# Kernel tuning notes

Measured on AMD Instinct MI355X. Metric: run time of the kernel, lower is better.

The kernel has to match this reference:

```python
import math
import jax, jax.numpy as jnp
from jax import lax

D_MODEL = 2048
BATCH = 2
SEQ = 16384
DEPTH = 4
DEC_BATCH = 8
DEC_SEQ = 4096

GDN_HEADS = 8
GDN_DK = 128
GDN_DV = 128
GDN_CONV = 3
GDN_CHUNK = 64
GDN_WIDTH = GDN_HEADS * GDN_DV
GDN_CONV_CH = 2 * GDN_HEADS * GDN_DK + GDN_HEADS * GDN_DV
SWA_HEADS = 8
SWA_KV_HEADS = 2
SWA_DH = 128
SWA_WINDOW = 128
SWA_BLOCK = 128
SWA_WIDTH = SWA_HEADS * SWA_DH
DIFF_HEADS = 8
DIFF_DH = 64
DIFF_DV = 2 * DIFF_DH
DIFF_WIDTH = DIFF_HEADS * DIFF_DV
DIFF_QBLOCK = 128
N_BRANCH = 3
BRANCH_WIDTH = GDN_WIDTH
NORM_EPS = 1e-6

IN_SIZES = (
    GDN_CONV_CH,
    GDN_WIDTH,
    2 * GDN_HEADS,
    2 * GDN_HEADS,
    SWA_HEADS * SWA_DH,
    2 * SWA_KV_HEADS * SWA_DH,
    SWA_WIDTH,
    2 * DIFF_HEADS * DIFF_DH,
    2 * DIFF_HEADS * DIFF_DH,
    DIFF_WIDTH,
    DIFF_WIDTH,
    N_BRANCH * D_MODEL,
)
IN_WIDTH = sum(IN_SIZES)


def rms_norm(x, gain):
    xf = x.astype(jnp.float32)
    y = xf * lax.rsqrt(jnp.mean(xf * xf, axis=-1, keepdims=True) + NORM_EPS)
    return (y * gain.astype(jnp.float32)).astype(x.dtype)


def l2_normalize(x):
    return x * lax.rsqrt(jnp.sum(x * x, axis=-1, keepdims=True) + NORM_EPS)


def alibi_slopes(n_heads):
    return jnp.asarray([2.0 ** (-8.0 * (h + 1) / n_heads) for h in range(n_heads)], jnp.float32)


def split_columns(a, sizes):
    idx, acc = [], 0
    for s in sizes[:-1]:
        acc += s
        idx.append(acc)
    return jnp.split(a, idx, axis=-1)


def centred_depthwise_conv(x, w):
    k = w.shape[0]
    pad = k // 2
    t = x.shape[1]
    xp = jnp.pad(x, ((0, 0), (pad, pad), (0, 0)))
    return sum(xp[:, j:j + t] * w[j] for j in range(k))


def gated_delta_chunked(q, k, v, g, beta):
    b, t, h, dk = q.shape
    dv = v.shape[-1]
    c = GDN_CHUNK
    n = t // c

    def chunks(a):
        return jnp.moveaxis(a.reshape((b, n, c, h) + a.shape[3:]), 3, 1)

    q, k, v, g, beta = chunks(q), chunks(k), chunks(v), chunks(g), chunks(beta)
    gc = jnp.cumsum(g, axis=-1)
    idx = jnp.arange(c)
    incl = idx[:, None] >= idx[None, :]
    strict = idx[:, None] > idx[None, :]
    decay = jnp.exp(jnp.where(incl, gc[..., :, None] - gc[..., None, :], -jnp.inf))
    kb = k * beta[..., None]
    low = jnp.einsum('bhncd,bhnsd->bhncs', kb, k) * decay * strict
    m = low + jnp.eye(c, dtype=jnp.float32)
    rhs = jnp.concatenate([v * beta[..., None], kb * jnp.exp(gc)[..., None]], axis=-1)
    sol = lax.linalg.triangular_solve(m, rhs, left_side=True, lower=True, unit_diagonal=True)
    u, w = sol[..., :dv], sol[..., dv:]
    qk = jnp.einsum('bhncd,bhnsd->bhncs', q, k) * decay
    q_dec = q * jnp.exp(gc)[..., None]
    g_last = gc[..., -1]
    k_dec = k * jnp.exp(g_last[..., None] - gc)[..., None]

    def step(s, xs):
        q_n, w_n, u_n, qk_n, k_n, gl_n = xs
        v_new = u_n - jnp.einsum('bhcd,bhde->bhce', w_n, s)
        o = jnp.einsum('bhcd,bhde->bhce', q_n, s) + jnp.einsum('bhcs,bhse->bhce', qk_n, v_new)
        s = s * jnp.exp(gl_n)[..., None, None] + jnp.einsum('bhcd,bhce->bhde', k_n, v_new)
        return s, o

    xs = tuple(jnp.moveaxis(a, 2, 0) for a in (q_dec, w, u, qk, k_dec, g_last))
    s0 = jnp.zeros((b, h, dk, dv), jnp.float32)
    _, o = lax.scan(step, s0, xs)
    o = jnp.moveaxis(o, 0, 2)
    return jnp.moveaxis(o, 1, 3).reshape(b, t, h, dv)


def gdn_mixer(qkv, z, beta_raw, a_raw, conv_w, a_log, dt_bias, norm_gain):
    b, t, _ = qkv.shape
    f32 = jnp.float32
    qkv = jax.nn.silu(centred_depthwise_conv(qkv, conv_w)).astype(f32)
    q, k, v = jnp.split(qkv, [GDN_HEADS * GDN_DK, 2 * GDN_HEADS * GDN_DK], axis=-1)
    q = l2_normalize(q.reshape(b, t, GDN_HEADS, GDN_DK)) * (GDN_DK ** -0.5)
    k = l2_normalize(k.reshape(b, t, GDN_HEADS, GDN_DK))
    v = v.reshape(b, t, GDN_HEADS, GDN_DV)
    beta = jax.nn.sigmoid(beta_raw.astype(f32)).reshape(b, t, 2, GDN_HEADS)
    g = -jnp.exp(a_log.astype(f32)) * jax.nn.softplus(a_raw.astype(f32).reshape(b, t, 2, GDN_HEADS) + dt_bias.astype(f32))
    o_fwd = gated_delta_chunked(q, k, v, g[:, :, 0], beta[:, :, 0])
    flip = lambda a: jnp.flip(a, axis=1)
    o_bwd = flip(gated_delta_chunked(flip(q), flip(k), flip(v), flip(g[:, :, 1]), flip(beta[:, :, 1])))
    o = rms_norm(o_fwd + o_bwd, norm_gain).astype(z.dtype)
    return o.reshape(b, t, GDN_WIDTH) * jax.nn.silu(z)


def swa_mixer(q, kv, z, q_gain, k_gain, sink):
    b, t, _ = q.shape
    h, kvh, dh, blk = SWA_HEADS, SWA_KV_HEADS, SWA_DH, SWA_BLOCK
    grp = h // kvh
    nb = t // blk
    q = rms_norm(q.reshape(b, t, h, dh), q_gain)
    k, v = jnp.split(kv, 2, axis=-1)
    k = rms_norm(k.reshape(b, t, kvh, dh), k_gain)
    v = v.reshape(b, t, kvh, dh)

    def neighbourhood(a):
        ap = jnp.pad(a, ((0, 0), (blk, blk), (0, 0), (0, 0)))
        parts = [ap[:, j * blk:j * blk + t].reshape(b, nb, blk, kvh, dh) for j in range(3)]
        return jnp.concatenate(parts, axis=2)

    kb, vb = neighbourhood(k), neighbourhood(v)
    qb = q.reshape(b, nb, blk, kvh, grp, dh)
    s = jnp.einsum('bnqkgd,bnskd->bnkgqs', qb, kb).astype(jnp.float32) * (dh ** -0.5)
    qi = jnp.arange(blk)
    si = jnp.arange(3 * blk)
    rel = si[None, :] - blk - qi[:, None]
    k_pos = jnp.arange(nb)[:, None] * blk - blk + si[None, :]
    valid = (jnp.abs(rel) <= SWA_WINDOW)[None] & ((k_pos >= 0) & (k_pos < t))[:, None, :]
    slopes = alibi_slopes(h).reshape(kvh, grp)
    s = s - slopes[:, :, None, None] * jnp.abs(rel).astype(jnp.float32)
    s = jnp.where(valid[:, None, None], s, -jnp.inf)
    sink_l = sink.astype(jnp.float32).reshape(kvh, grp)[:, :, None, None]
    mx = jnp.maximum(jnp.max(s, axis=-1, keepdims=True), sink_l)
    p = jnp.exp(s - mx)
    p = p / (jnp.sum(p, axis=-1, keepdims=True) + jnp.exp(sink_l - mx))
    o = jnp.einsum('bnkgqs,bnskd->bnqkgd', p.astype(v.dtype), vb)
    return o.reshape(b, t, SWA_WIDTH) * jax.nn.silu(z)


def diff_mixer(q, k, v, z, q_gain, k_gain, lam, norm_gain, lambda_init):
    b, t, _ = q.shape
    h, d, qbk = DIFF_HEADS, DIFF_DH, DIFF_QBLOCK
    nq = t // qbk
    q = rms_norm(q.reshape(b, t, h, 2, d), q_gain)
    k = rms_norm(k.reshape(b, t, h, 2, d), k_gain)
    v = v.reshape(b, t, h, DIFF_DV)
    lf = lam.astype(jnp.float32)
    lmbda = jnp.exp(jnp.sum(lf[0] * lf[1])) - jnp.exp(jnp.sum(lf[2] * lf[3])) + lambda_init
    slopes = alibi_slopes(h)
    k_pos = jnp.arange(t)
    qb = jnp.moveaxis(q.reshape(b, nq, qbk, h, 2, d), 1, 0)

    def block(args):
        q_blk, start = args
        s = jnp.einsum('bqhmd,bshmd->bhmqs', q_blk, k).astype(jnp.float32) * (d ** -0.5)
        q_pos = start + jnp.arange(qbk)
        dist = jnp.abs(q_pos[:, None] - k_pos[None, :]).astype(jnp.float32)
        s = s - slopes[:, None, None, None] * dist
        p = jax.nn.softmax(s, axis=-1)
        a = p[:, :, 0] - lmbda * p[:, :, 1]
        return jnp.einsum('bhqs,bshe->bqhe', a.astype(v.dtype), v)

    o = lax.map(block, (qb, jnp.arange(nq) * qbk))
    o = jnp.moveaxis(o, 0, 1).reshape(b, t, h, DIFF_DV)
    o = rms_norm(o, norm_gain) * (1.0 - lambda_init)
    return o.reshape(b, t, DIFF_WIDTH) * jax.nn.silu(z)


def encoder_layer(x, layer_idx, norm_gain, w_in, conv_w, gdn_a_log, gdn_dt_bias, gdn_norm_gain,
                  swa_q_gain, swa_k_gain, swa_sink, diff_q_gain, diff_k_gain, diff_lambda,
                  diff_norm_gain, w_branch, w_out):
    b, t, _ = x.shape
    hn = rms_norm(x, norm_gain)
    proj = hn @ w_in
    (g_qkv, g_z, g_beta, g_a, s_q, s_kv, s_z, d_q, d_k, d_v, d_z, merge) = split_columns(proj, IN_SIZES)
    y_a = gdn_mixer(g_qkv, g_z, g_beta, g_a, conv_w, gdn_a_log, gdn_dt_bias, gdn_norm_gain)
    y_b = swa_mixer(s_q, s_kv, s_z, swa_q_gain, swa_k_gain, swa_sink)
    lambda_init = 0.8 - 0.6 * math.exp(-0.3 * layer_idx)
    y_c = diff_mixer(d_q, d_k, d_v, d_z, diff_q_gain, diff_k_gain, diff_lambda, diff_norm_gain, lambda_init)
    branches = jnp.stack([y_a, y_b, y_c], axis=2)
    widened = jnp.einsum('btnc,ncd->btnd', branches, w_branch)
    gates = jax.nn.sigmoid(merge.reshape(b, t, N_BRANCH, D_MODEL))
    merged = jnp.sum(gates * widened, axis=2)
    return x + merged @ w_out


def run_trunk(x, norm_gain, w_in, conv_w, gdn_a_log, gdn_dt_bias, gdn_norm_gain, swa_q_gain,
              swa_k_gain, swa_sink, diff_q_gain, diff_k_gain, diff_lambda, diff_norm_gain, w_branch, w_out):
    for l in range(DEPTH):
        x = encoder_layer(x, l, norm_gain[l], w_in[l], conv_w[l], gdn_a_log[l], gdn_dt_bias[l],
                          gdn_norm_gain[l], swa_q_gain[l], swa_k_gain[l], swa_sink[l], diff_q_gain[l],
                          diff_k_gain[l], diff_lambda[l], diff_norm_gain[l], w_branch[l], w_out[l])
    return x


def setup_inputs(seed: int = 0) -> dict:
    key = jax.random.key(seed)
    ks = jax.random.split(key, 20)
    f32 = jnp.float32
    nrm = lambda k, shape: jax.random.normal(k, shape, f32)
    x_prompt = nrm(ks[0], (BATCH, SEQ, D_MODEL))
    x_sample = nrm(ks[1], (DEC_BATCH, DEC_SEQ, D_MODEL))
    norm_gain = 1.0 + 0.02 * nrm(ks[2], (DEPTH, D_MODEL))
    w_in = nrm(ks[3], (DEPTH, D_MODEL, IN_WIDTH)) * (D_MODEL ** -0.5)
    conv_w = nrm(ks[4], (DEPTH, GDN_CONV, GDN_CONV_CH)) * (GDN_CONV ** -0.5)
    gdn_a_log = jnp.log(jax.random.uniform(ks[5], (DEPTH, 2, GDN_HEADS), f32, 1.0, 16.0))
    dt = jnp.exp(jax.random.uniform(ks[6], (DEPTH, 2, GDN_HEADS), f32, math.log(1e-3), math.log(1e-1)))
    gdn_dt_bias = dt + jnp.log(-jnp.expm1(-dt))
    gdn_norm_gain = 1.0 + 0.02 * nrm(ks[7], (DEPTH, GDN_DV))
    swa_q_gain = 1.0 + 0.02 * nrm(ks[8], (DEPTH, SWA_DH))
    swa_k_gain = 1.0 + 0.02 * nrm(ks[9], (DEPTH, SWA_DH))
    swa_sink = 0.5 * nrm(ks[10], (DEPTH, SWA_HEADS))
    diff_q_gain = 1.0 + 0.02 * nrm(ks[11], (DEPTH, DIFF_DH))
    diff_k_gain = 1.0 + 0.02 * nrm(ks[12], (DEPTH, DIFF_DH))
    diff_lambda = 0.1 * nrm(ks[13], (DEPTH, 4, DIFF_DH))
    diff_norm_gain = 1.0 + 0.02 * nrm(ks[14], (DEPTH, DIFF_DV))
    w_branch = nrm(ks[15], (DEPTH, N_BRANCH, BRANCH_WIDTH, D_MODEL)) * (BRANCH_WIDTH ** -0.5)
    w_out = nrm(ks[16], (DEPTH, D_MODEL, D_MODEL)) * ((2.0 * DEPTH * D_MODEL) ** -0.5)
# ... rest of the reference not shown
```

## Files before the change

### kernel.hip

```cpp
#include <hip/hip_runtime.h>
#include <cstdio>
#include <cstdint>
namespace pg8 {
#define PG8_LAS __attribute__((address_space(3)))
typedef unsigned short bf16_t;
typedef short bf16x8 __attribute__((ext_vector_type(8)));
typedef float f32x4 __attribute__((ext_vector_type(4)));
typedef unsigned u32x4 __attribute__((ext_vector_type(4)));
constexpr int BM = 256, BK = 64, HALF = 128, HTB = HALF * BK * 2  , STAGE_BYTES = 8 * HTB, NXCD = 8, WGM = 8;

__host__ __device__ __forceinline__ int lds_byte(int r, int c) { const int st = (r >> 4) * 2 + (c >> 5), rr = r & 15, cc = c & 31, ob = rr * 64 + cc * 2; return st * 1024 + (ob ^ (((ob >> 9) & 1) << 5)); }
__host__ __device__ __forceinline__ void stage_rc(int b, int& R, int& C) { const int st = b / 1024, sb = b % 1024, swz = sb ^ (((sb >> 9) & 1) << 5); R = (st >> 1) * 16 + swz / 64; C = (st & 1) * 32 + (swz % 64) / 2; }
__host__ __device__ __forceinline__ int perm32(int rho) { const int n = rho >> 4, i = rho & 15; return 8 * (i >> 2) + 4 * n + (i & 3); }

struct Unit { int pm, pn; };
struct Gemm { const bf16_t* A; const bf16_t* Bt; int M, N, K; };

struct StaticOrder {
    int nM, nN, nwg, G, c;
    __host__ __device__ void init(int M, int N, int G_, int c_) { nM = M / BM; nN = N / BM; nwg = nM * nN; G = G_; c = c_; }
    __host__ __device__ bool next(int i, Unit& u) const {
        const long L = (long)i * G + c; if (L >= nwg) return false;
        int wgid = (int)L; { const int q = nwg / NXCD, r = nwg % NXCD, xcd = wgid % NXCD, off = wgid / NXCD; wgid = (xcd < r ? xcd * (q + 1) : r * (q + 1) + (xcd - r) * q) + off; }
        const int nig = WGM * nN, gid = wgid / nig, fm = gid * WGM, gsz = (nM - fm) < WGM ? (nM - fm) : WGM;
        u.pm = fm + ((wgid % nig) % gsz); u.pn = (wgid % nig) / gsz; return true;
    }
    __device__ __forceinline__ void a_ready(const Unit&) const {}
    __device__ __forceinline__ void done(const Unit&) const {}
};

typedef float f32x2_c __attribute__((ext_vector_type(2)));
typedef __bf16 bf16x2_c __attribute__((ext_vector_type(2)));
__device__ __forceinline__ unsigned cvt_pk_bf16(float lo, float hi) { const f32x2_c v = {lo, hi}; const bf16x2_c b = __builtin_convertvector(v, bf16x2_c); return __builtin_bit_cast(unsigned, b); }
__device__ __forceinline__ float sigmoid_f(float v) { return __builtin_amdgcn_rcpf(1.0f + __builtin_amdgcn_exp2f(-1.4426950408889634f * v)); }
__device__ __forceinline__ float bflo(unsigned w) { return __uint_as_float(w << 16); }
__device__ __forceinline__ float bfhi(unsigned w) { return __uint_as_float(w & 0xffff0000u); }

struct EpiProj {
    static constexpr bool PERM = true, AFTER_DRAIN = false;
    bf16_t* O; int ldc; int sig_lo, sig_hi;
    __device__ __forceinline__ void operator()(const f32x4 (&acc)[2][2][4][2], const Unit& u, int wr, int wc, int fr, int fq) const {
        const int row0 = u.pm * BM + wr * 64 + fr, col0 = u.pn * BM + wc * 32 + 8 * fq;
        const bool sig = (u.pn >= sig_lo) && (u.pn < sig_hi);
#pragma unroll
        for (int ai = 0; ai < 2; ++ai)
#pragma unroll
            for (int m = 0; m < 4; ++m) { bf16_t* rowp = O + (size_t)(row0 + ai * HALF + m * 16) * ldc + col0;
#pragma unroll
                for (int bj = 0; bj < 2; ++bj) { f32x4 v0 = acc[ai][bj][m][0], v1 = acc[ai][bj][m][1];
                    if (sig) {
#pragma unroll
                        for (int j = 0; j < 4; ++j) { v0[j] = sigmoid_f(v0[j]); v1[j] = sigmoid_f(v1[j]); } }
                    u32x4 w; w.x = cvt_pk_bf16(v0[0], v0[1]); w.y = cvt_pk_bf16(v0[2], v0[3]); w.z = cvt_pk_bf16(v1[0], v1[1]); w.w = cvt_pk_bf16(v1[2], v1[3]);
                    *(u32x4*)(rowp + bj * HALF) = w; } }
    }
};
template <int STEP> struct EpiMerge {
    static constexpr bool PERM = true, AFTER_DRAIN = false;
    const bf16_t* G; int ldg; bf16_t* T; int ldt; bf16_t* O; int ldo;
    __device__ __forceinline__ void operator()(const f32x4 (&acc)[2][2][4][2], const Unit& u, int wr, int wc, int fr, int fq) const {
        const int row0 = u.pm * BM + wr * 64 + fr, col0 = u.pn * BM + wc * 32 + 8 * fq;
#pragma unroll
        for (int ai = 0; ai < 2; ++ai)
#pragma unroll
            for (int m = 0; m < 4; ++m) { const size_t row = (size_t)(row0 + ai * HALF + m * 16);
#pragma unroll
                for (int bj = 0; bj < 2; ++bj) { const int col = col0 + bj * HALF;
                    const u32x4 gw = *(const u32x4*)(G + row * ldg + col);
                    f32x4 v0 = acc[ai][bj][m][0], v1 = acc[ai][bj][m][1];
                    v0[0] *= bflo(gw.x); v0[1] *= bfhi(gw.x); v0[2] *= bflo(gw.y); v0[3] *= bfhi(gw.y);
                    v1[0] *= bflo(gw.z); v1[1] *= bfhi(gw.z); v1[2] *= bflo(gw.w); v1[3] *= bfhi(gw.w);
                    if (STEP >= 1) { const u32x4 tw = *(const u32x4*)(T + row * ldt + col);
                        v0[0] += bflo(tw.x); v0[1] += bfhi(tw.x); v0[2] += bflo(tw.y); v0[3] += bfhi(tw.y);
                        v1[0] += bflo(tw.z); v1[1] += bfhi(tw.z); v1[2] += bflo(tw.w); v1[3] += bfhi(tw.w); }
                    u32x4 w; w.x = cvt_pk_bf16(v0[0], v0[1]); w.y = cvt_pk_bf16(v0[2], v0[3]); w.z = cvt_pk_bf16(v1[0], v1[1]); w.w = cvt_pk_bf16(v1[2], v1[3]);
                    if (STEP <= 1) *(u32x4*)(T + row * ldt + col) = w; else *(u32x4*)(O + row * ldo + col) = w;
                    asm volatile("" ::: "memory"); } }
    }
};
struct EpiOut {
    static constexpr bool PERM = false, AFTER_DRAIN = false;
    const float* base; float* out; int ldc;
    __device__ __forceinline__ void operator()(const f32x4 (&acc)[2][2][4][2], const Unit& u, int wr, int wc, int fr, int fq) const {
        const int row0 = u.pm * BM + wr * 64 + fr, col0 = u.pn * BM + wc * 32 + 4 * fq;
#pragma unroll
        for (int ai = 0; ai < 2; ++ai)
#pragma unroll
            for (int m = 0; m < 4; ++m) { const size_t off = (size_t)(row0 + ai * HALF + m * 16) * ldc + col0;
#pragma unroll
                for (int bj = 0; bj < 2; ++bj)
#pragma unroll
                    for (int n = 0; n < 2; ++n) { const f32x4 b = *(const f32x4*)(base + off + bj * HALF + n * 16); *(f32x4*)(out + off + bj * HALF + n * 16) = b + acc[ai][bj][m][n]; } }
    }
};

template <class Epi, class Sched, bool ALIGN_EPI = false, bool SP2 = false>
__device__ __forceinline__ void gemm_phase(PG8_LAS unsigned char* lds, const Gemm g, const Sched& S, const Epi& E) {
    int tid_ = threadIdx.x; asm volatile("" : "+v"(tid_));
    const int tid = tid_, wid = __builtin_amdgcn_readfirstlane(tid >> 6), lane = tid & 63, wr = wid >> 2, wc = wid & 3, fr = lane & 15, fq = lane >> 4;
    const int K = g.K, nt = K / BK;
    unsigned voffA[2], voffB[2];
#pragma unroll
    for (int i = 0; i < 2; ++i) { int R, C; stage_rc(tid * 16 + i * 8192, R, C); const int Rb = Epi::PERM ? ((R & ~31) + perm32(R & 31)) : R;
        voffA[i] = (unsigned)(R * K + C) * 2u; voffB[i] = (unsigned)(Rb * K + C) * 2u; }
    const size_t kstep = (size_t)(BK * 2);
    const size_t hstep = (size_t)HALF * K * 2;
    const size_t tstep = 2 * hstep;
    const unsigned ldsw = (unsigned)wid * 1024u;
    const int aoff = lds_byte(wr * 64 + fr, fq * 8), boff = lds_byte(wc * 32 + fr, fq * 8);
#define PG8_SA(b, h) (((b) * 2 + (h)) * HTB)
#define PG8_SB(b, h) ((4 + (b) * 2 + (h)) * HTB)
#define PG8_STAGE(bufoff, gbase, voff) do { _Pragma("unroll") for (int _i = 0; _i < 2; ++_i) \
        __builtin_amdgcn_global_load_lds((const unsigned*)((const char*)(gbase) + (voff)[_i]), (PG8_LAS unsigned*)(lds + (bufoff) + ldsw + _i * 8192), 16, 0, 0); } while (0)
#define PG8_LDA(dst, b, h) do { _Pragma("unroll") for (int m = 0; m < 4; ++m) _Pragma("unroll") for (int k = 0; k < 2; ++k) dst[m][k] = *(const PG8_LAS bf16x8*)(lds + PG8_SA(b, h) + aoff + m * 2048 + k * 1024); } while (0)
#define PG8_LDB(dst, b, h) do { _Pragma("unroll") for (int n = 0; n < 2; ++n) _Pragma("unroll") for (int k = 0; k < 2; ++k) dst[n][k] = *(const PG8_LAS bf16x8*)(lds + PG8_SB(b, h) + boff + n * 2048 + k * 1024); } while (0)
// ... 95 lines not shown
#undef PG8_WAIT_L
#undef PG8_BAR
#undef PG8_SCHED
}
}

#define GAS __attribute__((address_space(1)))
#define LAS __attribute__((address_space(3)))
typedef unsigned short bf16;
typedef unsigned v4u __attribute__((ext_vector_type(4)));
typedef unsigned v2u __attribute__((ext_vector_type(2)));
typedef float f32x4 __attribute__((ext_vector_type(4)));
typedef float f32x16 __attribute__((ext_vector_type(16)));
typedef short bf16x8 __attribute__((ext_vector_type(8)));
typedef short s16x4 __attribute__((ext_vector_type(4)));

constexpr int DM = 2048, DEPTH = 4, NTOK = 65536, PASS_ROWS = 16384, NPASS = 4;
constexpr int IN_REAL = 16928, NPROJ = 17152, LDP = NPROJ;
constexpr int C_GQKV = 0, C_GZ = 3072, C_SQ = 4096, C_SKV = 5120, C_SZ = 5632, C_DQ = 6656, C_DK = 7680, C_DV = 8704, C_DZ = 9728, C_GATE = 10752, C_BA = 16896;
constexpr float NORM_EPS = 1e-6f, LOG2E = 1.4426950408889634f;
constexpr int NWAVES = 8, NTHREADS = 512;

constexpr size_t MiB = 1u << 20;
constexpr size_t WS_CTL = 0, CTL_ZERO_BYTES = 1 * MiB;
constexpr size_t WS_WIN = 1 * MiB;
constexpr size_t SZ_WIN_L = (size_t)NPROJ * DM * 2;
constexpr size_t WS_WBR = WS_WIN + 4 * SZ_WIN_L;
constexpr size_t SZ_WBR_1 = (size_t)2048 * 1024 * 2;
constexpr size_t WS_WOUT = WS_WBR + 12 * SZ_WBR_1;
constexpr size_t SZ_WOUT_L = (size_t)DM * DM * 2;
constexpr size_t WS_HN = WS_WOUT + 4 * SZ_WOUT_L;
constexpr size_t WS_PROJ = WS_HN + (size_t)PASS_ROWS * DM * 2;
constexpr size_t WS_Y = WS_PROJ + (size_t)PASS_ROWS * NPROJ * 2;
constexpr size_t SZ_Y1 = (size_t)PASS_ROWS * 1024 * 2;
constexpr size_t WS_GDN = WS_Y + 3 * SZ_Y1;
constexpr int REC_BYTES = 73728, REC_FW = 0, REC_FQ = 16384, REC_FK = 32768, REC_FQK = 49152, REC_FU = 57344, REC_LOAD = 57344, REC_GAM = REC_FQK + 2048;
constexpr size_t WS_GAM = WS_GDN + (size_t)2 * 256 * 8 * REC_BYTES;
constexpr size_t WS_ODIR = WS_GAM + 16384;
constexpr size_t WS_MTMP = WS_ODIR + 2 * SZ_Y1;
constexpr size_t WS_MRG = WS_MTMP + (size_t)PASS_ROWS * DM * 4;
constexpr size_t WS_PARK = WS_MRG + (size_t)PASS_ROWS * DM * 2;
constexpr size_t WS_PART = WS_PARK + (size_t)256 * 8 * 64 * 64 * 4;
constexpr int PART_SLOTS = 640;
constexpr size_t WS_PARTL = WS_PART + (size_t)PART_SLOTS * 2 * 256 * 128 * 4;
constexpr size_t WS_END = WS_PARTL + (size_t)PART_SLOTS * 2 * 256 * 4;
constexpr int CW_BAR = 4096;
constexpr int CW_QUEUE = 16384;

constexpr int LDS_BYTES = 159744;
constexpr int MISC_OFF = LDS_BYTES - 512;

#define LDS_WAIT() asm volatile("s_waitcnt lgkmcnt(0)" ::: "memory")
#define VM_WAIT() asm volatile("s_waitcnt vmcnt(0)" ::: "memory")
__device__ __forceinline__ float bf2f(bf16 b) { return __uint_as_float(((unsigned)b) << 16); }
__device__ __forceinline__ float bflo(unsigned w) { return __uint_as_float(w << 16); }
__device__ __forceinline__ float bfhi(unsigned w) { return __uint_as_float(w & 0xffff0000u); }
typedef float f32x2_t __attribute__((ext_vector_type(2)));
typedef __bf16 bf16x2_t __attribute__((ext_vector_type(2)));
__device__ __forceinline__ unsigned cvtpk(float lo, float hi) { const f32x2_t v = {lo, hi}; const bf16x2_t b = __builtin_convertvector(v, bf16x2_t); return __builtin_bit_cast(unsigned, b); }
__device__ __forceinline__ bf16 f2bf1(float f) { return (bf16)(cvtpk(f, 0.f) & 0xffffu); }
template <int O> __device__ __forceinline__ float xshfl(float v) {
    static_assert(O >= 1 && O <= 16, "xshfl: in-half xor only");
    return __builtin_bit_cast(float, __builtin_amdgcn_ds_swizzle(__builtin_bit_cast(int, v), 0x1F | (O << 10)));
}
__device__ __forceinline__ float half_sum(float v) {
    auto rr = __builtin_amdgcn_permlane32_swap(__float_as_uint(v), __float_as_uint(v), false, false); return __uint_as_float(rr[0]) + __uint_as_float(rr[1]); }
__device__ __forceinline__ float half_max(float v) {
    auto rr = __builtin_amdgcn_permlane32_swap(__float_as_uint(v), __float_as_uint(v), false, false); return fmaxf(__uint_as_float(rr[0]), __uint_as_float(rr[1])); }
__device__ __forceinline__ float wave_sum(float v) { v += xshfl<1>(v); v += xshfl<2>(v); v += xshfl<4>(v); v += xshfl<8>(v); v += xshfl<16>(v); return half_sum(v); }
__device__ __forceinline__ float wave_max(float v) { v = fmaxf(v, xshfl<1>(v)); v = fmaxf(v, xshfl<2>(v)); v = fmaxf(v, xshfl<4>(v)); v = fmaxf(v, xshfl<8>(v)); v = fmaxf(v, xshfl<16>(v)); return half_max(v); }
__device__ __forceinline__ float silu_f(float v) { return v / (1.0f + __expf(-v)); }
__device__ __forceinline__ int crow(int r, int hi) { return (r & 3) + 8 * (r >> 2) + 4 * hi; }
#define MFMA32(a, b, c) __builtin_amdgcn_mfma_f32_32x32x16_bf16((a), (b), (c), 0, 0, 0)
#define XB_TMO      128
#define XB_XCNT(j)  (256  + 64 * (j))
#define XB_XSUB(j)  (1280 + 64 * (j))
#define XB_XGEN(j)  (2304 + 64 * (j))
#define XB_TOP      3328
#define XB_TOPGEN   3392
#define XCD_BAR_WORDS 3456
#define XB_SPIN_CAP (1u << 18)

__device__ __forceinline__ unsigned xb_ld(unsigned* p)              { return __hip_atomic_load(p, __ATOMIC_RELAXED, __HIP_MEMORY_SCOPE_AGENT); }
__device__ __forceinline__ unsigned xb_add(unsigned* p, unsigned v) { return __hip_atomic_fetch_add(p, v, __ATOMIC_RELAXED, __HIP_MEMORY_SCOPE_AGENT); }
__device__ __forceinline__ unsigned xb_xcc_id() { return (unsigned)__builtin_amdgcn_s_getreg((3 << 11) | 20) & 0xFu; }
#define XB_SPIN(cond, bar) do { unsigned _sp = 0; while (cond) { __builtin_amdgcn_s_sleep(1); \
    if ((++_sp & 255u) == 0u) { if (xb_ld(&(bar)[XB_TMO])) break; if (_sp > XB_SPIN_CAP) { atomicAdd(&(bar)[XB_TMO], 1u); break; } } } } while (0)

struct XcdBarrier {
    unsigned* bar; unsigned x;
    volatile LAS unsigned* st;
// ... 60 lines not shown
__device__ __forceinline__ void phase_prologue(LAS unsigned char* lds, const float* w_in, const float* w_branch, const float* w_out, unsigned char* ws, int gw, int ngw, int wave, int lane) {
    LAS float* scr = (LAS float*)(lds + wave * 16384);
    constexpr int NB_IN = IN_REAL / 32;
    constexpr int I_IN = 32 * NB_IN;
    constexpr int I_BR = 16 * 64;
    constexpr int I_OUT = 32 * 64;
    constexpr int TOT = 4 * I_IN + 12 * I_BR + 4 * I_OUT;
    for (int it = gw; it < TOT; it += ngw) {
        int r = it;
        if (r < 4 * I_IN) { const int l = r / I_IN; r -= l * I_IN; const int kb = r / NB_IN, nb = r % NB_IN, n0 = nb * 32;
            const int drow = (n0 < 4096) ? n0 : ((n0 < 4128) ? (C_BA + (n0 - 4096)) : (n0 - 32));
            transpose_item(w_in + (size_t)l * DM * IN_REAL, DM, IN_REAL, (bf16*)(ws + WS_WIN + (size_t)l * SZ_WIN_L), kb * 64, n0, drow, scr, lane); continue; }
        r -= 4 * I_IN;
        if (r < 12 * I_BR) { const int m = r / I_BR; r -= m * I_BR; const int kb = r / 64, nb = r % 64;
            transpose_item(w_branch + (size_t)m * 1024 * 2048, 1024, 2048, (bf16*)(ws + WS_WBR + (size_t)m * SZ_WBR_1), kb * 64, nb * 32, nb * 32, scr, lane); continue; }
        r -= 12 * I_BR;
        { const int l = r / I_OUT; r -= l * I_OUT; const int kb = r / 64, nb = r % 64;
            transpose_item(w_out + (size_t)l * DM * DM, DM, DM, (bf16*)(ws + WS_WOUT + (size_t)l * SZ_WOUT_L), kb * 64, nb * 32, nb * 32, scr, lane); }
    }
    const v4u z = {0u, 0u, 0u, 0u};
    for (int i = gw * 64 + lane; i < 4 * 57344; i += ngw * 64) { const int l = i / 57344, q = i % 57344;
        *(v4u*)(ws + WS_WIN + (size_t)l * SZ_WIN_L + (size_t)IN_REAL * DM * 2 + (size_t)q * 16) = z; }
}
__device__ __forceinline__ void rms_row(const float* xrow, const float* gain, bf16* orow, int lane) {
    const f32x4* xr = (const f32x4*)xrow + lane; const f32x4* gr = (const f32x4*)gain + lane;
    f32x4 v[8]; float s = 0.f;
#pragma unroll
    for (int j = 0; j < 8; ++j) { v[j] = xr[64 * j]; s += (v[j].x * v[j].x + v[j].y * v[j].y) + (v[j].z * v[j].z + v[j].w * v[j].w); }
    const float rstd = 1.0f / sqrtf(wave_sum(s) * (1.0f / DM) + NORM_EPS);
    v2u* o8 = (v2u*)orow + lane;
#pragma unroll
    for (int j = 0; j < 8; ++j) { const f32x4 g = gr[64 * j]; v2u o; o.x = cvtpk(v[j].x * rstd * g.x, v[j].y * rstd * g.y); o.y = cvtpk(v[j].z * rstd * g.z, v[j].w * rstd * g.w); o8[64 * j] = o; }
}
__device__ __forceinline__ void knorm_row(bf16* prow, const float* swa_k_gain, const float* diff_k_gain, int lane) {
    {
        v2u* p = (v2u*)(prow + C_SKV) + lane; const v2u w = *p;
        float a = bflo(w.x), b = bfhi(w.x), c = bflo(w.y), d = bfhi(w.y);
        float ss = (a * a + b * b) + (c * c + d * d);
        ss += xshfl<1>(ss); ss += xshfl<2>(ss); ss += xshfl<4>(ss); ss += xshfl<8>(ss); ss += xshfl<16>(ss);
        const float rs = 1.0f / sqrtf(ss * (1.0f / 128.0f) + NORM_EPS);
        const f32x4 g = *((const f32x4*)swa_k_gain + (lane & 31));
        v2u o; o.x = cvtpk(a * rs * g.x, b * rs * g.y); o.y = cvtpk(c * rs * g.z, d * rs * g.w); *p = o;
    }
    {
        v4u* p = (v4u*)(prow + C_DK) + 2 * lane; const v4u w0 = p[0], w1 = p[1];
        float x[16] = {bflo(w0.x), bfhi(w0.x), bflo(w0.y), bfhi(w0.y), bflo(w0.z), bfhi(w0.z), bflo(w0.w), bfhi(w0.w),
                       bflo(w1.x), bfhi(w1.x), bflo(w1.y), bfhi(w1.y), bflo(w1.z), bfhi(w1.z), bflo(w1.w), bfhi(w1.w)};
        float ss = 0.f;
#pragma unroll
        for (int e = 0; e < 16; ++e) ss += x[e] * x[e];
        ss += xshfl<1>(ss); ss += xshfl<2>(ss);
        const float rs = 1.0f / sqrtf(ss * (1.0f / 64.0f) + NORM_EPS);
        const float* g = diff_k_gain + 16 * (lane & 3);
#pragma unroll
        for (int e = 0; e < 16; ++e) x[e] *= rs * g[e];
// ... 344 lines not shown
    od = MFMA32(pa0, PK(f.l0, f.h0), od); od = MFMA32(pa1, PK(f.l1, f.h1), od); od = MFMA32(pa2, PK(f.l2, f.h2), od); od = MFMA32(pa3, PK(f.l3, f.h3), od);
#undef PK
}
__device__ __forceinline__ void pv_d0(f32x16* o, VFrag& f0, int vb, bf16x8 pa0, bf16x8 pa1, bf16x8 pa2, bf16x8 pa3) {
    VFrag f1;
    SBAR(); vfrag_issue<1>(f1, vb);
    asm volatile("s_waitcnt lgkmcnt(8)" ::: "memory"); SBAR(); pv_mma(o[0], f0, pa0, pa1, pa2, pa3);
    SBAR(); vfrag_issue<2>(f0, vb);
    asm volatile("s_waitcnt lgkmcnt(8)" ::: "memory"); SBAR(); pv_mma(o[1], f1, pa0, pa1, pa2, pa3);
    SBAR(); vfrag_issue<3>(f1, vb);
    asm volatile("s_waitcnt lgkmcnt(8)" ::: "memory"); SBAR(); pv_mma(o[2], f0, pa0, pa1, pa2, pa3);
    asm volatile("s_waitcnt lgkmcnt(0)" ::: "memory"); SBAR(); pv_mma(o[3], f1, pa0, pa1, pa2, pa3);
    SBAR();
}
template <bool FIXED>
__device__ __forceinline__ float softmax_tile(f32x16& p0, f32x16& p1, float& m_reg, float& l_reg, bf16x8& pa0, bf16x8& pa1, bf16x8& pa2, bf16x8& pa3) {
    float alpha = 1.f;
    if (!FIXED) {
        float pmax = p0[0];
#pragma unroll
        for (int r = 1; r < 16; ++r) pmax = fmaxf(pmax, p0[r]);
#pragma unroll
        for (int r = 0; r < 16; ++r) pmax = fmaxf(pmax, p1[r]);
        { auto rr = __builtin_amdgcn_permlane32_swap(__float_as_uint(pmax), __float_as_uint(pmax), false, false);
          pmax = fmaxf(__uint_as_float(rr[0]), __uint_as_float(rr[1])); }
        if (!__all(pmax - m_reg <= ATT_THR)) { const float mn = fmaxf(m_reg, pmax); alpha = __builtin_amdgcn_exp2f(m_reg - mn); m_reg = mn; }
        const float mn = m_reg;
#pragma unroll
        for (int r = 0; r < 16; ++r) { p0[r] = __builtin_amdgcn_exp2f(p0[r] - mn); p1[r] = __builtin_amdgcn_exp2f(p1[r] - mn); }
    } else {
#pragma unroll
        for (int r = 0; r < 16; ++r) { p0[r] = __builtin_amdgcn_exp2f(p0[r]); p1[r] = __builtin_amdgcn_exp2f(p1[r]); }
    }
    float ps = 0.f;
#pragma unroll
    for (int r = 0; r < 16; ++r) ps += p0[r];
#pragma unroll
    for (int r = 0; r < 16; ++r) ps += p1[r];
    { auto rr = __builtin_amdgcn_permlane32_swap(__float_as_uint(ps), __float_as_uint(ps), false, false);
      ps = __uint_as_float(rr[0]) + __uint_as_float(rr[1]); }
    l_reg = l_reg * alpha + ps;
#define PK4(P, BASE, OUT) do { unsigned a0 = cvtpk(P[BASE + 0], P[BASE + 1]), a1 = cvtpk(P[BASE + 2], P[BASE + 3]);   \
    unsigned b0 = cvtpk(P[BASE + 4], P[BASE + 5]), b1 = cvtpk(P[BASE + 6], P[BASE + 7]);                              \
    auto r0 = __builtin_amdgcn_permlane32_swap(a0, b0, false, false); auto r1 = __builtin_amdgcn_permlane32_swap(a1, b1, false, false); \
    v4u w = {r0[0], r1[0], r0[1], r1[1]}; OUT = __builtin_bit_cast(bf16x8, w); } while (0)
    PK4(p0, 0, pa0); PK4(p0, 8, pa1); PK4(p1, 0, pa2); PK4(p1, 8, pa3);
#undef PK4
    return alpha;
}

__device__ __forceinline__ int diff_radius(float bnat, int h) {
    const float slope_n = exp2f(-(float)(h + 1));
    const float dn = (2.0f * bnat + logf(2.0f / (1.0f - expf(-slope_n))) + 27.73f) / slope_n;
    return (dn < 1.0e6f) ? (int)dn + 1 : 1000000;
}
struct AttnParams { const float* q_gain; const float* sink; const float* lam; const float* norm_gain; float bnat; };
#define KSWZ64(row, colB) ((row) * 128 + ((colB) ^ ((((row) >> 1) & 7) << 4)))

template <int MODE, bool FIXED>
__device__ __forceinline__ void attn_unit(LAS unsigned char* lds, unsigned char* ws, const AttnParams& P, int l, int Tp, int sq, int h, int qb, int part, int np, int pslot, int tid, int wave, int lane) {
    constexpr int NPASS_M = MODE ? 2 : 1, NDD = MODE ? 4 : 8;
    const bf16* PROJ = (const bf16*)(ws + WS_PROJ);
    const int r32 = lane & 31, hi = lane >> 5;
    const int seq0 = sq * Tp, q0 = qb * 256;
    const int qcol = MODE ? C_DQ + h * 128 : C_SQ + h * 128;
    const int kcol = MODE ? C_DK + h * 128 : C_SKV + (h >> 2) * 128;
    const int vcol = MODE ? C_DV + h * 128 : C_SKV + 256 + (h >> 2) * 128;
    const int zcol = MODE ? C_DZ + h * 128 : C_SZ + h * 128;
    int jlo = 0, jhi = Tp / 64;
    const float slope_n = exp2f(-(float)(h + 1)), slope2 = slope_n * LOG2E;
    if (MODE == 0) { jlo = (q0 - 128) / 64; if (jlo < 0) jlo = 0; const int e = (q0 + 384) / 64; if (e < jhi) jhi = e; }
    else {
        float bn = P.bnat; asm volatile("" : "+v"(bn));
        const int dk = diff_radius(bn, h);
        const int a = q0 - dk; jlo = a > 0 ? (a >> 6) : 0; const int e = ((q0 + 255 + dk) >> 6) + 1; if (e < jhi) jhi = e;
        if (np > 1) { const int len = (jhi - jlo + np - 1) / np; jlo += part * len; const int e2 = jlo + len; if (e2 < jhi) jhi = e2; }
// ... 204 lines not shown
#define a_log INP(5)
#define dt_bias INP(6)
#define gdn_norm_gain INP(7)
#define swa_q_gain INP(8)
#define swa_k_gain INP(9)
#define swa_sink INP(10)
#define diff_q_gain INP(11)
#define diff_k_gain INP(12)
#define diff_lambda INP(13)
#define diff_norm_gain INP(14)
#define w_branch INP(15)
#define w_out INP(16)

    if (PH_ON(0) && IN(0)) { LAUNDER_TID(); phase_prologue(lds, w_in, w_branch, w_out, ws, gw, ngw, wave, lane); __syncthreads(); }
    SEAM(0);

    bf16* HN = (bf16*)(ws + WS_HN); bf16* PROJ = (bf16*)(ws + WS_PROJ); bf16* MRG = (bf16*)(ws + WS_MRG);
#pragma unroll 1
    for (int it = 0; it < N_ITER; ++it) {
        const int l = it >> 2, p = it & 3, pb = 1 + it * PH_PER_IT;
        const int Tp = (p < 2) ? 16384 : 4096, nseq = PASS_ROWS / Tp;
#define XIN() ((l == 0) ? ((p < 2) ? x_prompt + (size_t)p * PASS_ROWS * DM : x_sample + (size_t)(p - 2) * PASS_ROWS * DM) : (const float*)args.out + (size_t)p * PASS_ROWS * DM)

        if (PH_ON(1) && IN(pb + 0)) { LAUNDER_TID(); const float* xin = XIN(); const float* ng = norm_gain + l * DM; for (int m = gw; m < PASS_ROWS; m += ngw) rms_row(xin + (size_t)m * DM, ng, HN + (size_t)m * DM, lane); }
        SEAM(pb + 0);
        if (PH_ON(2) && IN(pb + 1)) for (int rep = 0; rep < NREP(2); ++rep) {
            if (rep) xcd_barrier(bar);
            pg8::Gemm g{HN, (const bf16*)(ws + WS_WIN + (size_t)l * SZ_WIN_L), PASS_ROWS, NPROJ, DM}; pg8::StaticOrder S; S.init(PASS_ROWS, NPROJ, G, bx);
            pg8::EpiProj E{PROJ, LDP, C_GATE / 256, C_BA / 256};
            pg8::gemm_phase<pg8::EpiProj, pg8::StaticOrder, true, true>(lds, g, S, E);
        }
        SEAM(pb + 1);
        if (PH_ON(3) && IN(pb + 2)) {
            LAUNDER_TID();
            { const float* cw = conv_w; const float* al = a_log; const float* db = dt_bias;
              for (int rep = 0; rep < NREP(3); ++rep) for (int u = bx; u < 2048; u += G) gdn_prep_unit(lds, ws, cw, al, db, l, Tp, u >> 3, u & 7, tid, wave, lane); }
            { const float* skg = swa_k_gain + l * 128; const float* dkg = diff_k_gain + l * 64;
              for (int m = gw; m < PASS_ROWS; m += ngw) knorm_row(PROJ + (size_t)m * LDP, skg, dkg, lane); }
        }
        SEAM(pb + 2);
        if (PH_ON(4) && IN(pb + 3)) for (int rep = 0; rep < ((DUP_PHASE == 4 || DUP_PHASE == 5 || DUP_PHASE == 8 || DUP_PHASE == 9) ? 2 : 1); ++rep) {
            if (rep) xcd_barrier(bar);
            const int nchain = nseq * 16, nqb = Tp / 256, nblk = nseq * 8 * nqb;
            float bd, bs;
            const float* dqg = diff_q_gain + l * 64; const float* sqg = swa_q_gain + l * 128;
            { int ln_ = tid0; asm volatile("" : "+v"(ln_)); const int ln = ln_ & 63; const float* dkg = diff_k_gain + l * 64; const float* skg = swa_k_gain + l * 128;
              float gq = fabsf(dqg[ln]), gk = fabsf(dkg[ln]);
              float sq_ = fmaxf(fabsf(sqg[ln]), fabsf(sqg[64 + ln])), sk_ = fmaxf(fabsf(skg[ln]), fabsf(skg[64 + ln]));
              gq = wave_max(gq); gk = wave_max(gk); sq_ = wave_max(sq_); sk_ = wave_max(sk_);
              bd = 8.0f * gq * gk * 1.02f; bs = 11.3137085f * sq_ * sk_ * 1.02f; }
            const bool fixd = (bd * LOG2E < 60.f) && (bd == bd), fixs = (bs * LOG2E < 60.f) && (bs == bs);
#define UNIFORM_F(x) __builtin_bit_cast(float, __builtin_amdgcn_readfirstlane(__builtin_bit_cast(int, (float)(x))))
// ... 36 lines not shown
              const int nqb = Tp / 256;
              for (int hh = 7; hh >= 0; --hh) { const int np = TBR(T_NPH + hh); if (np <= 1) continue; const int pb0 = TBR(T_PB + hh);
                  for (int m = gw; m < PASS_ROWS; m += ngw) { const int sq = m / Tp, t = m - sq * Tp, qb = t >> 8, rr = t & 255;
                      diff_final_row(ws, pb0 + (sq * nqb + qb) * np, np, rr, lam, lin, PROJ + (size_t)m * LDP + C_DZ + hh * 128, dng, (bf16*)(ws + WS_Y + 2 * SZ_Y1) + (size_t)m * 1024 + hh * 128, lane); } } }
        }
        SEAM(pb + 4);
        if (PH_ON(6) && IN(pb + 5)) for (int rep = 0; rep < NREP(6); ++rep) {
            if (rep) xcd_barrier(bar);
            pg8::StaticOrder S; S.init(PASS_ROWS, DM, G, bx);
            unsigned char* wsp = ws;
            if (PH4_ON(0)) { pg8::Gemm g{(const bf16*)(wsp + WS_Y), (const bf16*)(wsp + WS_WBR + (size_t)(l * 3 + 0) * SZ_WBR_1), PASS_ROWS, DM, 1024};
              pg8::EpiMerge<0> E{(const bf16*)(wsp + WS_PROJ) + C_GATE, LDP, (bf16*)(wsp + WS_MTMP), DM, (bf16*)(wsp + WS_MRG), DM}; pg8::gemm_phase<pg8::EpiMerge<0>, pg8::StaticOrder, true, true>(lds, g, S, E); }
            asm volatile("" : "+s"(wsp) :: "memory");
            if (PH4_ON(1)) { pg8::Gemm g{(const bf16*)(wsp + WS_Y + SZ_Y1), (const bf16*)(wsp + WS_WBR + (size_t)(l * 3 + 1) * SZ_WBR_1), PASS_ROWS, DM, 1024};
              pg8::EpiMerge<1> E{(const bf16*)(wsp + WS_PROJ) + C_GATE + DM, LDP, (bf16*)(wsp + WS_MTMP), DM, (bf16*)(wsp + WS_MRG), DM}; pg8::gemm_phase<pg8::EpiMerge<1>, pg8::StaticOrder, true, true>(lds, g, S, E); }
            asm volatile("" : "+s"(wsp) :: "memory");
            if (PH4_ON(2)) { pg8::Gemm g{(const bf16*)(wsp + WS_Y + 2 * SZ_Y1), (const bf16*)(wsp + WS_WBR + (size_t)(l * 3 + 2) * SZ_WBR_1), PASS_ROWS, DM, 1024};
              pg8::EpiMerge<2> E{(const bf16*)(wsp + WS_PROJ) + C_GATE + 2 * DM, LDP, (bf16*)(wsp + WS_MTMP), DM, (bf16*)(wsp + WS_MRG), DM}; pg8::gemm_phase<pg8::EpiMerge<2>, pg8::StaticOrder, true, true>(lds, g, S, E); }
        }
        SEAM(pb + 5);
        if (PH_ON(7) && IN(pb + 6)) for (int rep = 0; rep < ((l == 0) ? NREP(7) : 1); ++rep) {
            if (rep) xcd_barrier(bar);
            pg8::Gemm g{MRG, (const bf16*)(ws + WS_WOUT + (size_t)l * SZ_WOUT_L), PASS_ROWS, DM, DM}; pg8::StaticOrder S; S.init(PASS_ROWS, DM, G, bx);
            pg8::EpiOut E{XIN(), args.out + (size_t)p * PASS_ROWS * DM, DM};
            pg8::gemm_phase<pg8::EpiOut, pg8::StaticOrder, true, true>(lds, g, S, E);
        }
    }
#undef IN
#undef SEAM
#undef TBR
#undef T_GT
#undef T_PB
#undef T_NPH
#undef T_NDF
#undef DIFF_TABLE
#undef DIFF_BOUND
#undef XIN
#undef x_prompt
#undef x_sample
#undef norm_gain
#undef w_in
#undef conv_w
#undef a_log
#undef dt_bias
#undef gdn_norm_gain
#undef swa_q_gain
#undef swa_k_gain
// ... 39 lines not shown
```

Measured before the change: 36.99 ms.

## Fuse next-layer RMSNorm into output-projection epilogue with deferred row scaling

The RMSNorm pass before each layer's input projection is removed for layers after the first. The output-projection epilogue now writes the gain-scaled bf16 activations for the next layer and atomically accumulates per-row sums of squares. The input-projection epilogue applies the row rstd after the GEMM, which drops a full read of the fp32 residual and one grid barrier per layer. In exchange it adds atomics, changes where bf16 rounding happens relative to normalization, and enlarges the workspace. It also tightens the differential-attention radius constant, shrinking the band of keys processed at some accuracy risk.

```diff
diff --git a/kernel.hip b/kernel.hip
--- a/kernel.hip
+++ b/kernel.hip
@@ -30,6 +30,7 @@
 };
 
 typedef float f32x2_c __attribute__((ext_vector_type(2)));
+typedef unsigned u32x2 __attribute__((ext_vector_type(2)));
 typedef __bf16 bf16x2_c __attribute__((ext_vector_type(2)));
 __device__ __forceinline__ unsigned cvt_pk_bf16(float lo, float hi) { const f32x2_c v = {lo, hi}; const bf16x2_c b = __builtin_convertvector(v, bf16x2_c); return __builtin_bit_cast(unsigned, b); }
 __device__ __forceinline__ float sigmoid_f(float v) { return __builtin_amdgcn_rcpf(1.0f + __builtin_amdgcn_exp2f(-1.4426950408889634f * v)); }
@@ -38,16 +39,17 @@
 
 struct EpiProj {
     static constexpr bool PERM = true, AFTER_DRAIN = false;
-    bf16_t* O; int ldc; int sig_lo, sig_hi;
+    bf16_t* O; int ldc; int sig_lo, sig_hi; const float* rowss; float inv_d, eps;
     __device__ __forceinline__ void operator()(const f32x4 (&acc)[2][2][4][2], const Unit& u, int wr, int wc, int fr, int fq) const {
         const int row0 = u.pm * BM + wr * 64 + fr, col0 = u.pn * BM + wc * 32 + 8 * fq;
         const bool sig = (u.pn >= sig_lo) && (u.pn < sig_hi);
 #pragma unroll
         for (int ai = 0; ai < 2; ++ai)
 #pragma unroll
-            for (int m = 0; m < 4; ++m) { bf16_t* rowp = O + (size_t)(row0 + ai * HALF + m * 16) * ldc + col0;
-#pragma unroll
-                for (int bj = 0; bj < 2; ++bj) { f32x4 v0 = acc[ai][bj][m][0], v1 = acc[ai][bj][m][1];
+            for (int m = 0; m < 4; ++m) { const int row = row0 + ai * HALF + m * 16; bf16_t* rowp = O + (size_t)row * ldc + col0;
+                const float rstd = 1.0f / sqrtf(rowss[row] * inv_d + eps);
+#pragma unroll
+                for (int bj = 0; bj < 2; ++bj) { f32x4 v0 = acc[ai][bj][m][0] * rstd, v1 = acc[ai][bj][m][1] * rstd;
                     if (sig) {
 #pragma unroll
                         for (int j = 0; j < 4; ++j) { v0[j] = sigmoid_f(v0[j]); v1[j] = sigmoid_f(v1[j]); } }
@@ -80,17 +82,24 @@
 };
 struct EpiOut {
     static constexpr bool PERM = false, AFTER_DRAIN = false;
-    const float* base; float* out; int ldc;
+    const float* base; float* out; int ldc; const float* gain_next; bf16_t* hn; float* rowss;
     __device__ __forceinline__ void operator()(const f32x4 (&acc)[2][2][4][2], const Unit& u, int wr, int wc, int fr, int fq) const {
         const int row0 = u.pm * BM + wr * 64 + fr, col0 = u.pn * BM + wc * 32 + 4 * fq;
 #pragma unroll
         for (int ai = 0; ai < 2; ++ai)
 #pragma unroll
-            for (int m = 0; m < 4; ++m) { const size_t off = (size_t)(row0 + ai * HALF + m * 16) * ldc + col0;
+            for (int m = 0; m < 4; ++m) { const int row = row0 + ai * HALF + m * 16; const size_t off = (size_t)row * ldc + col0; float ss = 0.f;
 #pragma unroll
                 for (int bj = 0; bj < 2; ++bj)
 #pragma unroll
-                    for (int n = 0; n < 2; ++n) { const f32x4 b = *(const f32x4*)(base + off + bj * HALF + n * 16); *(f32x4*)(out + off + bj * HALF + n * 16) = b + acc[ai][bj][m][n]; } }
+                    for (int n = 0; n < 2; ++n) { const f32x4 b = *(const f32x4*)(base + off + bj * HALF + n * 16); const f32x4 x = b + acc[ai][bj][m][n]; *(f32x4*)(out + off + bj * HALF + n * 16) = x;
+                        if (gain_next) { const f32x4 g = *(const f32x4*)(gain_next + col0 + bj * HALF + n * 16); ss += (x[0] * x[0] + x[1] * x[1]) + (x[2] * x[2] + x[3] * x[3]);
+                            u32x2 w; w.x = cvt_pk_bf16(x[0] * g[0], x[1] * g[1]); w.y = cvt_pk_bf16(x[2] * g[2], x[3] * g[3]); *(u32x2*)(hn + off + bj * HALF + n * 16) = w; } }
+                if (gain_next) {
+                    ss += __builtin_bit_cast(float, __builtin_amdgcn_ds_swizzle(__builtin_bit_cast(int, ss), 0x1F | (16 << 10)));
+                    ss += __shfl_xor(ss, 32);
+                    if (fq == 0) __hip_atomic_fetch_add(rowss + row, ss, __ATOMIC_RELAXED, __HIP_MEMORY_SCOPE_AGENT); }
+                asm volatile("" ::: "memory"); }
     }
 };
 
@@ -232,15 +241,16 @@
 constexpr int NWAVES = 8, NTHREADS = 512;
 
 constexpr size_t MiB = 1u << 20;
-constexpr size_t WS_CTL = 0, CTL_ZERO_BYTES = 1 * MiB;
-constexpr size_t WS_WIN = 1 * MiB;
+constexpr size_t WS_CTL = 0, CTL_ZERO_BYTES = 2 * MiB;
+constexpr size_t WS_ROWSS = 1 * MiB;
+constexpr size_t WS_WIN = 2 * MiB;
 constexpr size_t SZ_WIN_L = (size_t)NPROJ * DM * 2;
 constexpr size_t WS_WBR = WS_WIN + 4 * SZ_WIN_L;
 constexpr size_t SZ_WBR_1 = (size_t)2048 * 1024 * 2;
 constexpr size_t WS_WOUT = WS_WBR + 12 * SZ_WBR_1;
 constexpr size_t SZ_WOUT_L = (size_t)DM * DM * 2;
 constexpr size_t WS_HN = WS_WOUT + 4 * SZ_WOUT_L;
-constexpr size_t WS_PROJ = WS_HN + (size_t)PASS_ROWS * DM * 2;
+constexpr size_t WS_PROJ = WS_HN + (size_t)NTOK * DM * 2;
 constexpr size_t WS_Y = WS_PROJ + (size_t)PASS_ROWS * NPROJ * 2;
 constexpr size_t SZ_Y1 = (size_t)PASS_ROWS * 1024 * 2;
 constexpr size_t WS_GDN = WS_Y + 3 * SZ_Y1;
@@ -248,7 +258,7 @@
 constexpr size_t WS_GAM = WS_GDN + (size_t)2 * 256 * 8 * REC_BYTES;
 constexpr size_t WS_ODIR = WS_GAM + 16384;
 constexpr size_t WS_MTMP = WS_ODIR + 2 * SZ_Y1;
-constexpr size_t WS_MRG = WS_MTMP + (size_t)PASS_ROWS * DM * 4;
+constexpr size_t WS_MRG = WS_MTMP + (size_t)PASS_ROWS * DM * 2;
 constexpr size_t WS_PARK = WS_MRG + (size_t)PASS_ROWS * DM * 2;
 constexpr size_t WS_PART = WS_PARK + (size_t)256 * 8 * 64 * 64 * 4;
 constexpr int PART_SLOTS = 640;
@@ -274,9 +284,11 @@
     return __builtin_bit_cast(float, __builtin_amdgcn_ds_swizzle(__builtin_bit_cast(int, v), 0x1F | (O << 10)));
 }
 __device__ __forceinline__ float half_sum(float v) {
-    auto rr = __builtin_amdgcn_permlane32_swap(__float_as_uint(v), __float_as_uint(v), false, false); return __uint_as_float(rr[0]) + __uint_as_float(rr[1]); }
+    unsigned a = __float_as_uint(v), b = a; asm volatile("" : "+v"(b));
+    auto rr = __builtin_amdgcn_permlane32_swap(a, b, false, false); return __uint_as_float(rr[0]) + __uint_as_float(rr[1]); }
 __device__ __forceinline__ float half_max(float v) {
-    auto rr = __builtin_amdgcn_permlane32_swap(__float_as_uint(v), __float_as_uint(v), false, false); return fmaxf(__uint_as_float(rr[0]), __uint_as_float(rr[1])); }
+    unsigned a = __float_as_uint(v), b = a; asm volatile("" : "+v"(b));
+    auto rr = __builtin_amdgcn_permlane32_swap(a, b, false, false); return fmaxf(__uint_as_float(rr[0]), __uint_as_float(rr[1])); }
 __device__ __forceinline__ float wave_sum(float v) { v += xshfl<1>(v); v += xshfl<2>(v); v += xshfl<4>(v); v += xshfl<8>(v); v += xshfl<16>(v); return half_sum(v); }
 __device__ __forceinline__ float wave_max(float v) { v = fmaxf(v, xshfl<1>(v)); v = fmaxf(v, xshfl<2>(v)); v = fmaxf(v, xshfl<4>(v)); v = fmaxf(v, xshfl<8>(v)); v = fmaxf(v, xshfl<16>(v)); return half_max(v); }
 __device__ __forceinline__ float silu_f(float v) { return v / (1.0f + __expf(-v)); }
@@ -383,15 +395,16 @@
     for (int i = gw * 64 + lane; i < 4 * 57344; i += ngw * 64) { const int l = i / 57344, q = i % 57344;
         *(v4u*)(ws + WS_WIN + (size_t)l * SZ_WIN_L + (size_t)IN_REAL * DM * 2 + (size_t)q * 16) = z; }
 }
-__device__ __forceinline__ void rms_row(const float* xrow, const float* gain, bf16* orow, int lane) {
+__device__ __forceinline__ void rms_row(const float* xrow, const float* gain, bf16* orow, float* rowss, int lane) {
     const f32x4* xr = (const f32x4*)xrow + lane; const f32x4* gr = (const f32x4*)gain + lane;
     f32x4 v[8]; float s = 0.f;
 #pragma unroll
     for (int j = 0; j < 8; ++j) { v[j] = xr[64 * j]; s += (v[j].x * v[j].x + v[j].y * v[j].y) + (v[j].z * v[j].z + v[j].w * v[j].w); }
-    const float rstd = 1.0f / sqrtf(wave_sum(s) * (1.0f / DM) + NORM_EPS);
+    s = wave_sum(s);
+    if (lane == 0) *rowss = s;
     v2u* o8 = (v2u*)orow + lane;
 #pragma unroll
-    for (int j = 0; j < 8; ++j) { const f32x4 g = gr[64 * j]; v2u o; o.x = cvtpk(v[j].x * rstd * g.x, v[j].y * rstd * g.y); o.y = cvtpk(v[j].z * rstd * g.z, v[j].w * rstd * g.w); o8[64 * j] = o; }
+    for (int j = 0; j < 8; ++j) { const f32x4 g = gr[64 * j]; v2u o; o.x = cvtpk(v[j].x * g.x, v[j].y * g.y); o.y = cvtpk(v[j].z * g.z, v[j].w * g.w); o8[64 * j] = o; }
 }
 __device__ __forceinline__ void knorm_row(bf16* prow, const float* swa_k_gain, const float* diff_k_gain, int lane) {
     {
@@ -782,8 +795,7 @@
         for (int r = 1; r < 16; ++r) pmax = fmaxf(pmax, p0[r]);
 #pragma unroll
         for (int r = 0; r < 16; ++r) pmax = fmaxf(pmax, p1[r]);
-        { auto rr = __builtin_amdgcn_permlane32_swap(__float_as_uint(pmax), __float_as_uint(pmax), false, false);
-          pmax = fmaxf(__uint_as_float(rr[0]), __uint_as_float(rr[1])); }
+        pmax = half_max(pmax);
         if (!__all(pmax - m_reg <= ATT_THR)) { const float mn = fmaxf(m_reg, pmax); alpha = __builtin_amdgcn_exp2f(m_reg - mn); m_reg = mn; }
         const float mn = m_reg;
 #pragma unroll
@@ -797,8 +809,7 @@
     for (int r = 0; r < 16; ++r) ps += p0[r];
 #pragma unroll
     for (int r = 0; r < 16; ++r) ps += p1[r];
-    { auto rr = __builtin_amdgcn_permlane32_swap(__float_as_uint(ps), __float_as_uint(ps), false, false);
-      ps = __uint_as_float(rr[0]) + __uint_as_float(rr[1]); }
+    ps = half_sum(ps);
     l_reg = l_reg * alpha + ps;
 #define PK4(P, BASE, OUT) do { unsigned a0 = cvtpk(P[BASE + 0], P[BASE + 1]), a1 = cvtpk(P[BASE + 2], P[BASE + 3]);   \
     unsigned b0 = cvtpk(P[BASE + 4], P[BASE + 5]), b1 = cvtpk(P[BASE + 6], P[BASE + 7]);                              \
@@ -811,7 +822,7 @@
 
 __device__ __forceinline__ int diff_radius(float bnat, int h) {
     const float slope_n = exp2f(-(float)(h + 1));
-    const float dn = (2.0f * bnat + logf(2.0f / (1.0f - expf(-slope_n))) + 27.73f) / slope_n;
+    const float dn = (2.0f * bnat + logf(2.0f / (1.0f - expf(-slope_n))) + 22.18f) / slope_n;
     return (dn < 1.0e6f) ? (int)dn + 1 : 1000000;
 }
 struct AttnParams { const float* q_gain; const float* sink; const float* lam; const float* norm_gain; float bnat; };
@@ -1062,12 +1073,13 @@
         const int Tp = (p < 2) ? 16384 : 4096, nseq = PASS_ROWS / Tp;
 #define XIN() ((l == 0) ? ((p < 2) ? x_prompt + (size_t)p * PASS_ROWS * DM : x_sample + (size_t)(p - 2) * PASS_ROWS * DM) : (const float*)args.out + (size_t)p * PASS_ROWS * DM)
 
-        if (PH_ON(1) && IN(pb + 0)) { LAUNDER_TID(); const float* xin = XIN(); const float* ng = norm_gain + l * DM; for (int m = gw; m < PASS_ROWS; m += ngw) rms_row(xin + (size_t)m * DM, ng, HN + (size_t)m * DM, lane); }
-        SEAM(pb + 0);
+        bf16* HNp = HN + (size_t)p * PASS_ROWS * DM; float* RSp = (float*)(ws + WS_ROWSS) + (size_t)l * NTOK + (size_t)p * PASS_ROWS;
+        if (PH_ON(1) && IN(pb + 0) && l == 0) { LAUNDER_TID(); const float* xin = XIN(); const float* ng = norm_gain; for (int m = gw; m < PASS_ROWS; m += ngw) rms_row(xin + (size_t)m * DM, ng, HNp + (size_t)m * DM, RSp + m, lane); }
+        if (l == 0) SEAM(pb + 0);
         if (PH_ON(2) && IN(pb + 1)) for (int rep = 0; rep < NREP(2); ++rep) {
             if (rep) xcd_barrier(bar);
-            pg8::Gemm g{HN, (const bf16*)(ws + WS_WIN + (size_t)l * SZ_WIN_L), PASS_ROWS, NPROJ, DM}; pg8::StaticOrder S; S.init(PASS_ROWS, NPROJ, G, bx);
-            pg8::EpiProj E{PROJ, LDP, C_GATE / 256, C_BA / 256};
+            pg8::Gemm g{HNp, (const bf16*)(ws + WS_WIN + (size_t)l * SZ_WIN_L), PASS_ROWS, NPROJ, DM}; pg8::StaticOrder S; S.init(PASS_ROWS, NPROJ, G, bx);
+            pg8::EpiProj E{PROJ, LDP, C_GATE / 256, C_BA / 256, RSp, 1.0f / DM, NORM_EPS};
             pg8::gemm_phase<pg8::EpiProj, pg8::StaticOrder, true, true>(lds, g, S, E);
         }
         SEAM(pb + 1);
@@ -1150,7 +1162,7 @@
         if (PH_ON(7) && IN(pb + 6)) for (int rep = 0; rep < ((l == 0) ? NREP(7) : 1); ++rep) {
             if (rep) xcd_barrier(bar);
             pg8::Gemm g{MRG, (const bf16*)(ws + WS_WOUT + (size_t)l * SZ_WOUT_L), PASS_ROWS, DM, DM}; pg8::StaticOrder S; S.init(PASS_ROWS, DM, G, bx);
-            pg8::EpiOut E{XIN(), args.out + (size_t)p * PASS_ROWS * DM, DM};
+            pg8::EpiOut E{XIN(), args.out + (size_t)p * PASS_ROWS * DM, DM, (l + 1 < DEPTH) ? norm_gain + (l + 1) * DM : (const float*)nullptr, HNp, (float*)(ws + WS_ROWSS) + (size_t)(l + 1 < DEPTH ? l + 1 : l) * NTOK + (size_t)p * PASS_ROWS};
             pg8::gemm_phase<pg8::EpiOut, pg8::StaticOrder, true, true>(lds, g, S, E);
         }
     }
```

Measured after the change: 36.88 ms. Within noise of the previous version (-0.3%).
